# Optimization experiments

Measured on AMD Instinct MI355X. Metric: run time of the kernel, lower is better.

The kernel has to match this reference:

```python
import jax, jax.numpy as jnp
from jax import lax

D_MODEL = 1024
BATCH = 16
SEQ = 2048
DEPTH = 2

GRID_W = 64
CTX_LEN = 256
RET_HEADS = 4
RET_HEAD_DIM = 64
RET_WIDTH = RET_HEADS * RET_HEAD_DIM
RET_CHUNK = 128
ROPE_BASE = 10000.0
CONV_WIDTH = D_MODEL // 4
CONV_KERNEL = 31
GMLP_WIDTH = D_MODEL // 4
GMLP_GROUPS = 4
GMLP_CHUNK = 128
FNET_WIDTH = D_MODEL // 4
FNET_GROUPS = 4
N_BRANCH = 4
D_FF = ((8 * D_MODEL // 3 + 127) // 128) * 128
FFN_KERNEL = 3
EPS = 1e-6

RET_Q = 0
RET_K = RET_Q + RET_WIDTH
RET_V = RET_K + RET_WIDTH
RET_G = RET_V + RET_WIDTH
CONF_OFF = RET_G + RET_WIDTH
GMLP_OFF = CONF_OFF + 2 * CONV_WIDTH
FNET_OFF = GMLP_OFF + 2 * GMLP_WIDTH
GATE_OFF = FNET_OFF + FNET_WIDTH
IN_COLS = GATE_OFF + N_BRANCH * D_MODEL


def rms_norm(x, gain):
    xf = x.astype(jnp.float32)
    y = xf * lax.rsqrt(jnp.mean(xf * xf, axis=-1, keepdims=True) + EPS)
    return (y * gain.astype(jnp.float32)).astype(x.dtype)


def layer_norm(x, gain, bias):
    xf = x.astype(jnp.float32)
    xc = xf - jnp.mean(xf, axis=-1, keepdims=True)
    y = xc * lax.rsqrt(jnp.mean(xc * xc, axis=-1, keepdims=True) + EPS)
    return (y * gain.astype(jnp.float32) + bias.astype(jnp.float32)).astype(x.dtype)


def modulate(x, gain, shift, scale):
    return rms_norm(x, gain) * (1 + scale) + shift


def split_heads(t):
    return t.reshape(t.shape[0], t.shape[1], RET_HEADS, RET_HEAD_DIM)


def rotary(t, pos):
    half = t.shape[-1] // 2
    inv_freq = ROPE_BASE ** (-jnp.arange(half, dtype=jnp.float32) / half)
    ang = pos.astype(jnp.float32)[:, None] * inv_freq[None, :]
    cos = jnp.cos(ang)[None, :, None, :]
    sin = jnp.sin(ang)[None, :, None, :]
    tf = t.astype(jnp.float32)
    t1, t2 = tf[..., :half], tf[..., half:]
    return jnp.concatenate([t1 * cos - t2 * sin, t1 * sin + t2 * cos], axis=-1).astype(t.dtype)


def retention_q(proj, pos):
    return rotary(split_heads(proj[..., RET_Q:RET_K]), pos)


def retention_kv(kv_cols, pos):
    k = rotary(split_heads(kv_cols[..., :RET_WIDTH]), pos) * RET_HEAD_DIM ** -0.5
    v = split_heads(kv_cols[..., RET_WIDTH:])
    return k, v


def retention_scan(q, k, v, log_g, state0):
    B_, L, H, d = q.shape
    n_chunks = L // RET_CHUNK
    qc = q.reshape(B_, n_chunks, RET_CHUNK, H, d)
    kc = k.reshape(B_, n_chunks, RET_CHUNK, H, d)
    vc = v.reshape(B_, n_chunks, RET_CHUNK, H, d)
    idx = jnp.arange(RET_CHUNK, dtype=jnp.float32)
    diff = idx[:, None] - idx[None, :]
    decay_mask = jnp.where(diff >= 0, jnp.exp(log_g[:, None, None] * jnp.maximum(diff, 0.0)), 0.0)
    scores = jnp.einsum('bnihd,bnjhd->bnhij', qc, kc) * decay_mask
    intra = jnp.einsum('bnhij,bnjhd->bnihd', scores, vc)
    w_kv = jnp.exp(log_g[:, None] * (RET_CHUNK - 1 - idx)[None, :])
    kv = jnp.einsum('bnjhd,hj,bnjhe->bnhde', kc, w_kv, vc)
    chunk_decay = jnp.exp(log_g * RET_CHUNK)[None, :, None, None]

    def step(s, kv_n):
        return chunk_decay * s + kv_n, s

    _, prev = lax.scan(step, state0, jnp.moveaxis(kv, 1, 0))
    prev = jnp.moveaxis(prev, 0, 1)
    w_q = jnp.exp(log_g[:, None] * (idx + 1.0)[None, :])
    cross = jnp.einsum('bnihd,bnhde,hi->bnihe', qc, prev, w_q)
    return (intra + cross).reshape(B_, L, H, d)


def retention_final_state(k, v, log_g):
    L = k.shape[1]
    w = jnp.exp(log_g[:, None] * (L - 1 - jnp.arange(L, dtype=jnp.float32))[None, :])
    return jnp.einsum('blhd,hl,blhe->bhde', k, w, v)


def head_norm(o, gain):
    B_, L, H, d = o.shape
    of = o.astype(jnp.float32)
    oc = of - jnp.mean(of, axis=-1, keepdims=True)
    y = oc * lax.rsqrt(jnp.mean(oc * oc, axis=-1, keepdims=True) + EPS)
    return y.reshape(B_, L, H * d) * gain.astype(jnp.float32)


def depthwise_conv(x, w, b):
    nd = w.ndim - 1
    dn = {1: ('NWC', 'WIO', 'NWC'), 2: ('NHWC', 'HWIO', 'NHWC')}[nd]
    pad = [((kw - 1) // 2, (kw - 1) // 2) for kw in w.shape[:-1]]
    y = lax.conv_general_dilated(x, w[..., None, :], (1,) * nd, pad,
                                 dimension_numbers=dn, feature_group_count=x.shape[-1])
    return y + b


def conformer_conv(a, w_dw, b_dw, ln_g, ln_b, w_o):
    h = a[..., :CONV_WIDTH] * jax.nn.sigmoid(a[..., CONV_WIDTH:])
    h = depthwise_conv(h, w_dw, b_dw)
    h = jax.nn.silu(layer_norm(h, ln_g, ln_b))
    return h @ w_o


def spatial_gating(z, ln_g, ln_b, w_s, b_s, w_o):
    z = jax.nn.gelu(z, approximate=False)
    u, v = z[..., :GMLP_WIDTH], z[..., GMLP_WIDTH:]
    v = layer_norm(v, ln_g, ln_b)
    B_, L, _ = v.shape
    vc = v.reshape(B_, L // GMLP_CHUNK, GMLP_CHUNK, GMLP_GROUPS, GMLP_WIDTH // GMLP_GROUPS)
    sv = jnp.einsum('gij,bnjgc->bnigc', w_s, vc) + b_s.T[:, :, None]
    return (u * sv.reshape(B_, L, GMLP_WIDTH)) @ w_o


def fourier_mix(f, w_o):
    B_, L, _ = f.shape
    fg = f.astype(jnp.float32).reshape(B_, L, FNET_GROUPS, FNET_WIDTH // FNET_GROUPS)
    m = jnp.fft.fftn(fg, axes=(1, 3), norm='ortho').real
    return m.reshape(B_, L, FNET_WIDTH).astype(f.dtype) @ w_o


def token_mixers(proj, q, k, v, s_f, s_b, log_g, lp):
    o = retention_scan(q, k, v, log_g[0], s_f)
    o = o + retention_scan(q[:, ::-1], k[:, ::-1], v[:, ::-1], log_g[1], s_b)[:, ::-1]
    o = head_norm(o, lp['ret_gn']).astype(proj.dtype)
    ret = (jax.nn.silu(proj[..., RET_G:CONF_OFF]) * o) @ lp['w_ret_o']
    conf = conformer_conv(proj[..., CONF_OFF:GMLP_OFF], lp['conv_dw'], lp['conv_db'],
                          lp['conv_ln_g'], lp['conv_ln_b'], lp['w_conv_o'])
    gm = spatial_gating(proj[..., GMLP_OFF:FNET_OFF], lp['gmlp_ln_g'], lp['gmlp_ln_b'],
                        lp['gmlp_ws'], lp['gmlp_bs'], lp['w_gmlp_o'])
    fn = fourier_mix(proj[..., FNET_OFF:GATE_OFF], lp['w_fnet_o'])
    g = jax.nn.sigmoid(proj[..., GATE_OFF:] + lp['b_gate'])
    merged = (g[..., 0:D_MODEL] * ret + g[..., D_MODEL:2 * D_MODEL] * conf
              + g[..., 2 * D_MODEL:3 * D_MODEL] * gm + g[..., 3 * D_MODEL:] * fn)
    return merged @ lp['w_out']


def conv_ffn(h, w_up, dw, db, w_down, on_grid):
    up = h @ w_up
    a, b = up[..., :D_FF], up[..., D_FF:]
    if on_grid:
        B_, L, _ = a.shape
        rows = L // GRID_W
        a = depthwise_conv(a.reshape(B_, rows, GRID_W, D_FF), dw, db).reshape(B_, L, D_FF)
    else:
        a = depthwise_conv(a, dw[FFN_KERNEL // 2], db)
    return (jax.nn.silu(a) * b) @ w_down


def setup_inputs(seed: int = 0) -> dict:
    key = jax.random.key(seed)
    keys = iter(jax.random.split(key, 40))
    f32 = jnp.float32

    def nrm(shape, scale):
        return scale * jax.random.normal(next(keys), shape, f32)

    def ones_noisy(shape):
        return 1.0 + nrm(shape, 0.02)

    gamma0 = 1.0 - 2.0 ** (-5.0 - jnp.arange(RET_HEADS, dtype=f32))
    logit0 = jnp.log(gamma0) - jnp.log1p(-gamma0)
    return {
        'x': nrm((BATCH, SEQ, D_MODEL), 1.0),
        'c': nrm((BATCH, D_MODEL), 1.0),
        'ctx': nrm((BATCH, CTX_LEN, D_MODEL), 1.0),
        'c_ctx': nrm((D_MODEL,), 1.0),
        'w_ada': nrm((DEPTH, D_MODEL, 6 * D_MODEL), 0.5 * D_MODEL ** -0.5),
        'b_ada': nrm((DEPTH, 6 * D_MODEL), 0.02),
        'g_norm1': ones_noisy((DEPTH, D_MODEL)),
        'g_norm2': ones_noisy((DEPTH, D_MODEL)),
        'w_in': nrm((DEPTH, D_MODEL, IN_COLS), D_MODEL ** -0.5),
        'b_gate': nrm((DEPTH, N_BRANCH * D_MODEL), 0.02),
        'ret_decay': logit0 + nrm((DEPTH, 2, RET_HEADS), 0.1),
        'ret_gn': ones_noisy((DEPTH, RET_WIDTH)),
        'w_ret_o': nrm((DEPTH, RET_WIDTH, D_MODEL), RET_WIDTH ** -0.5),
        'conv_dw': nrm((DEPTH, CONV_KERNEL, CONV_WIDTH), CONV_KERNEL ** -0.5),
        'conv_db': nrm((DEPTH, CONV_WIDTH), 0.02),
        'conv_ln_g': ones_noisy((DEPTH, CONV_WIDTH)),
        'conv_ln_b': nrm((DEPTH, CONV_WIDTH), 0.02),
        'w_conv_o': nrm((DEPTH, CONV_WIDTH, D_MODEL), CONV_WIDTH ** -0.5),
        'gmlp_ln_g': ones_noisy((DEPTH, GMLP_WIDTH)),
        'gmlp_ln_b': nrm((DEPTH, GMLP_WIDTH), 0.02),
        'gmlp_ws': nrm((DEPTH, GMLP_GROUPS, GMLP_CHUNK, GMLP_CHUNK), GMLP_CHUNK ** -0.5),
        'gmlp_bs': ones_noisy((DEPTH, GMLP_GROUPS, GMLP_CHUNK)),
        'w_gmlp_o': nrm((DEPTH, GMLP_WIDTH, D_MODEL), GMLP_WIDTH ** -0.5),
        'w_fnet_o': nrm((DEPTH, FNET_WIDTH, D_MODEL), FNET_WIDTH ** -0.5),
        'w_out': nrm((DEPTH, D_MODEL, D_MODEL), D_MODEL ** -0.5),
        'w_ffn_up': nrm((DEPTH, D_MODEL, 2 * D_FF), D_MODEL ** -0.5),
        'ffn_dw': nrm((DEPTH, FFN_KERNEL, FFN_KERNEL, D_FF), 1.0 / FFN_KERNEL),
        'ffn_db': nrm((DEPTH, D_FF), 0.02),
        'w_ffn_down': nrm((DEPTH, D_FF, D_MODEL), D_FF ** -0.5),
        'g_final': ones_noisy((D_MODEL,)),
    }


def reference(x, c, ctx, c_ctx, w_ada, b_ada, g_norm1, g_norm2, w_in, b_gate, ret_decay, ret_gn,
              w_ret_o, conv_dw, conv_db, conv_ln_g, conv_ln_b, w_conv_o, gmlp_ln_g, gmlp_ln_b,
              gmlp_ws, gmlp_bs, w_gmlp_o, w_fnet_o, w_out, w_ffn_up, ffn_dw, ffn_db, w_ffn_down,
              g_final):
    B_, L, _ = x.shape
    n_ctx = ctx.shape[1]
    pos_ctx = jnp.arange(n_ctx, dtype=jnp.int32)
    pos_lat = n_ctx + jnp.arange(L, dtype=jnp.int32)
    xc = ctx
    for l in range(DEPTH):
        last = l == DEPTH - 1
        sh1, sc1, ga1, sh2, sc2, ga2 = jnp.split(jax.nn.silu(c) @ w_ada[l] + b_ada[l], 6, axis=-1)
        csh1, csc1, cga1, csh2, csc2, cga2 = jnp.split(jax.nn.silu(c_ctx) @ w_ada[l] + b_ada[l], 6, axis=-1)
        log_g = jax.nn.log_sigmoid(ret_decay[l].astype(jnp.float32))
        lp = dict(ret_gn=ret_gn[l], w_ret_o=w_ret_o[l], conv_dw=conv_dw[l], conv_db=conv_db[l],
                  conv_ln_g=conv_ln_g[l], conv_ln_b=conv_ln_b[l], w_conv_o=w_conv_o[l],
                  gmlp_ln_g=gmlp_ln_g[l], gmlp_ln_b=gmlp_ln_b[l], gmlp_ws=gmlp_ws[l],
                  gmlp_bs=gmlp_bs[l], w_gmlp_o=w_gmlp_o[l], w_fnet_o=w_fnet_o[l],
                  b_gate=b_gate[l], w_out=w_out[l])

        hc = modulate(xc, g_norm1[l], csh1, csc1)
        if last:
            k_c, v_c = retention_kv(hc @ w_in[l, :, RET_K:RET_G], pos_ctx)
        else:
            proj_c = hc @ w_in[l]
            k_c, v_c = retention_kv(proj_c[..., RET_K:RET_G], pos_ctx)
            zero = jnp.zeros((B_, RET_HEADS, RET_HEAD_DIM, RET_HEAD_DIM), jnp.float32)
            mix_c = token_mixers(proj_c, retention_q(proj_c, pos_ctx), k_c, v_c, zero, zero, log_g, lp)
        s_f = retention_final_state(k_c, v_c, log_g[0])
# ... rest of the reference not shown
```

## Files before the change

### kernel.hip

```cpp
#include <hip/hip_runtime.h>
#include <hip/hip_cooperative_groups.h>
#include <cstdio>
#include <cstdint>
namespace cg = cooperative_groups;

#define LAS __attribute__((address_space(3)))
typedef unsigned short bf16_t;
typedef short bf16x8 __attribute__((ext_vector_type(8)));
typedef float f32x4 __attribute__((ext_vector_type(4)));
typedef float f32x2 __attribute__((ext_vector_type(2)));
typedef unsigned u32x4 __attribute__((ext_vector_type(4)));
typedef unsigned u32x2 __attribute__((ext_vector_type(2)));

#ifndef ONE_LAUNCH
#define ONE_LAUNCH 1
#endif

constexpr int NTHREADS = 512, NWAVES = 8;
constexpr int NBLK = 256;
constexpr int D = 1024, NB = 16, SEQ = 2048, CTXL = 256, DFF = 2816;
constexpr int NCOLS = 6656;
constexpr int PMW = 2560, GTW = 4096, UPW = 5632;
constexpr int IN_COLS = 6400;
constexpr float EPS = 1e-6f;
// ... 356 lines not shown
            for (int m = 0; m < 4; ++m) {
                const int r0 = u.pm * 256 + ai * 128 + wr * 64 + m * 16;
                const float rs = rsv[ai * 4 + m];
                u32x4 wp[2];
#pragma unroll
                for (int bj = 0; bj < 2; ++bj) {
                    const f32x4 v0 = acc[ai][bj][m][0] * rs + sh[bj][0], v1 = acc[ai][bj][m][1] * rs + sh[bj][1];
                    wp[bj].x = cvt_pk_bf16(v0[0], v0[1]); wp[bj].y = cvt_pk_bf16(v0[2], v0[3]); wp[bj].z = cvt_pk_bf16(v1[0], v1[1]); wp[bj].w = cvt_pk_bf16(v1[2], v1[3]);
                }
                st_rows16x2(tb, PM + (size_t)r0 * PMW + ctile + wc * 32, PMW, fr, fq, wp[0], wp[1]);
            }
        return true;
    }
};
struct EpiUp {
    typedef pg8::NoPre Pre; static constexpr bool ZC = true;
    __device__ __forceinline__ Pre pre(const pg8::Unit&, int, int, int, int) const { return Pre{}; }
    static constexpr bool PERM = true; static constexpr int XST = 16;
    const float* ss; const float* shw; bf16_t* UP; int g;
    __device__ __forceinline__ void prefetch(const pg8::Unit& u, int wid, int lane, LAS unsigned char* shb) const {
        if (wid == 0) { const RowInfo ri = row_info(g, u.pm); __builtin_amdgcn_global_load_lds((const unsigned*)(shw + (size_t)ri.mi * UPW + u.pn * 256 + lane * 4), (LAS unsigned*)shb, 16, 0, 0); }
        else if (wid == 1) __builtin_amdgcn_global_load_lds((const unsigned*)(ss + u.pm * 256 + lane * 4), (LAS unsigned*)(shb + 1024), 16, 0, 0);
    }
    __device__ __forceinline__ bool operator()(f32x4 (&acc)[2][2][4][2], const pg8::Unit& u, int wr, int wc, int fr, int fq, LAS unsigned char* tb, const LAS unsigned char* shb, const Pre&) const {
        const int ctile = u.pn * 256, cb = wc * 32 + 8 * fq;
        f32x4 sh[2][2];
#pragma unroll
        for (int bj = 0; bj < 2; ++bj)
#pragma unroll
            for (int n = 0; n < 2; ++n) sh[bj][n] = *(const LAS f32x4*)(shb + (bj * 128 + cb + 4 * n) * 4);
        float rsv[8];
#pragma unroll
        for (int q = 0; q < 8; ++q) rsv[q] = __builtin_amdgcn_rsqf(*(const LAS float*)(shb + 1024 + ((q >> 2) * 128 + wr * 64 + (q & 3) * 16 + fr) * 4) * (1.0f / 1024.0f) + EPS);
#pragma unroll
        for (int ai = 0; ai < 2; ++ai)
#pragma unroll
            for (int m = 0; m < 4; ++m) {
                const int r = u.pm * 256 + ai * 128 + wr * 64 + m * 16 + fr;
                const float rs = rsv[ai * 4 + m];
                u32x4 w[2];
#pragma unroll
                for (int bj = 0; bj < 2; ++bj) {
                    const f32x4 v0 = acc[ai][bj][m][0] * rs + sh[bj][0], v1 = acc[ai][bj][m][1] * rs + sh[bj][1];
                    w[bj].x = cvt_pk_bf16(v0[0], v0[1]); w[bj].y = cvt_pk_bf16(v0[2], v0[3]); w[bj].z = cvt_pk_bf16(v1[0], v1[1]); w[bj].w = cvt_pk_bf16(v1[2], v1[3]);
                }
                st_rows16x2(tb, UP + (size_t)(r - fr) * UPW + ctile + wc * 32, UPW, fr, fq, w[0], w[1]);
            }
        return true;
    }
};
struct EpiResid {
    typedef pg8::NoPre Pre; static constexpr bool ZC = true;
    __device__ __forceinline__ Pre pre(const pg8::Unit&, int, int, int, int) const { return Pre{}; }
    static constexpr bool PERM = false; static constexpr int XST = 0;
    const float *xin_lat, *xin_ctx; float *xout_lat, *xout_ctx; const float* ga; const float* Gn; bf16_t* AP; float* ss; int g;
    __device__ __forceinline__ void prefetch(const pg8::Unit& u, int wid, int lane, LAS unsigned char* shb) const {
        if (wid == 0) { const RowInfo ri = row_info(g, u.pm); __builtin_amdgcn_global_load_lds((const unsigned*)(ga + (size_t)ri.mi * 6144 + u.pn * 256 + lane * 4), (LAS unsigned*)shb, 16, 0, 0); }
        else if (wid == 1 && Gn) { const RowInfo ri = row_info(g, u.pm); __builtin_amdgcn_global_load_lds((const unsigned*)(Gn + (size_t)ri.mi * 6144 + u.pn * 256 + lane * 4), (LAS unsigned*)(shb + 1024), 16, 0, 0); }
    }
    __device__ __forceinline__ bool operator()(f32x4 (&acc)[2][2][4][2], const pg8::Unit& u, int wr, int wc, int fr, int fq, LAS unsigned char* tb, const LAS unsigned char* shb, const Pre&) const {
        const RowInfo ri = row_info(g, u.pm);
        const float* xin = ri.is_ctx ? xin_ctx : xin_lat; float* xout = ri.is_ctx ? xout_ctx : xout_lat;
        const int l2 = fq * 16 + fr, r2 = l2 >> 2, q2 = l2 & 3;
        LAS unsigned char* wa = tb + 64 * fr + 16 * (fq ^ ((fr >> 2) & 3));
        const LAS unsigned char* ra = tb + 64 * r2 + 16 * (q2 ^ ((r2 >> 2) & 3));
        const int c0 = u.pn * 256 + wc * 32 + 4 * q2;
        const bool gnp = Gn != nullptr;
        const LAS unsigned char* gl = shb + (wc * 32 + 4 * q2) * 4;
        const size_t xbase = (ri.xrow0 + (size_t)(wr * 64 + r2)) * D + c0;
        const int rbase = u.pm * 256 + wr * 64 + r2;
        f32x4 xc[4], xn_[4];
#pragma unroll
        for (int q = 0; q < 4; ++q) xc[q] = *(const f32x4*)(xin + xbase + (q >> 1) * 128 + (q & 1) * 16);
#pragma unroll
        for (int st = 0; st < 8; ++st) {
            const int ai = st >> 2, m = st & 3;
            if (st < 7) { const int ai2 = (st + 1) >> 2, m2 = (st + 1) & 3; const size_t o2 = xbase + (size_t)(ai2 * 128 + m2 * 16) * D;
#pragma unroll
                for (int q = 0; q < 4; ++q) xn_[q] = *(const f32x4*)(xin + o2 + (q >> 1) * 128 + (q & 1) * 16); }
            asm volatile("" ::: "memory");
            const size_t xo = xbase + (size_t)(ai * 128 + m * 16) * D; const int r = rbase + ai * 128 + m * 16;
            float sq = 0.f;
#pragma unroll
            for (int q = 0; q < 4; ++q) { const int bj = q >> 1, n = q & 1;
                *(LAS f32x4*)wa = acc[ai][bj][m][n];
                const f32x4 at = *(const LAS f32x4*)ra;
                const f32x4 xv = xc[q] + *(const LAS f32x4*)(gl + (bj * 128 + n * 16) * 4) * at;
                *(f32x4*)(xout + xo + bj * 128 + n * 16) = xv;
                sq += (xv[0] * xv[0] + xv[1] * xv[1]) + (xv[2] * xv[2] + xv[3] * xv[3]);
                if (gnp) { const f32x4 a = xv * *(const LAS f32x4*)(gl + 1024 + (bj * 128 + n * 16) * 4); u32x2 w; w.x = cvt_pk_bf16(a[0], a[1]); w.y = cvt_pk_bf16(a[2], a[3]);
                    *(u32x2*)(AP + (size_t)r * D + c0 + bj * 128 + n * 16) = w; } }
            sq += dpp_mov<0xB1>(sq); sq += dpp_mov<0x4E>(sq);
            if (q2 == 0) atomicAdd(ss + r, sq);
            asm volatile("" ::: "memory");
#pragma unroll
            for (int q = 0; q < 4; ++q) xc[q] = xn_[q];
        }
        return true;
    }
};
struct EpiDft {
    typedef pg8::NoPre Pre; static constexpr bool ZC = true;
    __device__ __forceinline__ Pre pre(const pg8::Unit&, int, int, int, int) const { return Pre{}; }
    static constexpr bool PERM = true; static constexpr int XST = 0;
    bf16_t* S; int row_base, rows_per_seq; float scale;
    __device__ __forceinline__ void prefetch(const pg8::Unit&, int, int, LAS unsigned char*) const {}
    __device__ __forceinline__ bool operator()(f32x4 (&acc)[2][2][4][2], const pg8::Unit& u, int wr, int wc, int fr, int fq, LAS unsigned char* tb, const LAS unsigned char*, const Pre&) const {
        const int cb = wc * 32 + 8 * fq;
#pragma unroll
        for (int ai = 0; ai < 2; ++ai)
#pragma unroll
            for (int m = 0; m < 4; ++m) {
                const int r = row_base + u.pn * rows_per_seq + u.pm * 256 + ai * 128 + wr * 64 + m * 16 + fr;
#pragma unroll
                for (int bj = 0; bj < 2; ++bj) {
                    const f32x4 v0 = acc[ai][bj][m][0] * scale, v1 = acc[ai][bj][m][1] * scale;
                    u32x4 w; w.x = cvt_pk_bf16(v0[0], v0[1]); w.y = cvt_pk_bf16(v0[2], v0[3]); w.z = cvt_pk_bf16(v1[0], v1[1]); w.w = cvt_pk_bf16(v1[2], v1[3]);
                    st_rows16(tb, S + (size_t)(r - fr) * D + 768 + bj * 128 + wc * 32, D, fr, fq, w);
                }
            }
        return true;
    }
};
struct EpiMerge {
    static constexpr bool ZC = false;
    static constexpr bool PERM = true; static constexpr int NPQ = 4; static constexpr int XST = 2 * NPQ;
    const unsigned char* GT; bf16_t* MG;
    __device__ __forceinline__ void prefetch(const pg8::Unit&, int, int, LAS unsigned char*) const {}
    struct Pre { u32x2 ti[NPQ], tn[NPQ]; };
    __device__ __forceinline__ Pre pre(const pg8::Unit& u, int wr, int wc, int fr, int fq) const { Pre p_;
        const int i = u.seg, thr = ((wr * 4 + wc) * 64 + fq * 16 + fr) * 8;
        const unsigned char* gi = GT + (size_t)(u.pm * 16 + i * 4 + u.pn) * 16 * 4096 + thr;
        const unsigned char* gn = i < 3 ? gi + (size_t)4 * 16 * 4096 : gi;
#pragma unroll
        for (int q = 0; q < NPQ; ++q) { p_.ti[q] = *(const u32x2*)(gi + q * 4096); p_.tn[q] = *(const u32x2*)(gn + q * 4096); }
        return p_; }
    __device__ __forceinline__ bool operator()(f32x4 (&acc)[2][2][4][2], const pg8::Unit& u, int wr, int wc, int fr, int fq, LAS unsigned char* tb, const LAS unsigned char*, const Pre& p_) const {
        __builtin_amdgcn_s_waitcnt(0x0F78);
        const int cb = u.pn * 256 + wc * 32 + 8 * fq, i = u.seg;
        const int thr = ((wr * 4 + wc) * 64 + fq * 16 + fr) * 8;
        const unsigned char* gi = GT + (size_t)(u.pm * 16 + i * 4 + u.pn) * 16 * 4096 + thr;
        const unsigned char* gn = i < 3 ? gi + (size_t)4 * 16 * 4096 : gi;
        u32x2 ti[16], tn[16];
#pragma unroll
        for (int q = 0; q < 16; ++q) { if (q < NPQ) { ti[q] = p_.ti[q]; tn[q] = p_.tn[q]; } else { ti[q] = *(const u32x2*)(gi + q * 4096); tn[q] = *(const u32x2*)(gn + q * 4096); } }
        const unsigned last = i == 3 ? 0xffffffffu : 0u;
#pragma unroll
        for (int q = 0; q < 16; ++q) { const int ai = q >> 3, m = (q >> 1) & 3, bj = q & 1;
            f32x4 fa, fb;
// ... 173 lines not shown
#pragma unroll
                for (int q = 0; q < 8; ++q) { const int ch = 4 * (t0 + q) + gq;
                    const bf16x8 a0 = *(const LAS bf16x8*)(shb + c * 2048 + ((ch ^ (c & 7)) << 4)), a1 = *(const LAS bf16x8*)(shb + (16 + c) * 2048 + ((ch ^ (c & 7)) << 4));
                    acc0 = mfma16(a0, bfr[q], acc0); acc1 = mfma16(a1, bfr[q], acc1); }
            }
            const int n = nb16 * 16 + c;
#pragma unroll
            for (int r = 0; r < 4; ++r) dst[(size_t)(4 * gq + r) * ncol + n] = acc0[r];
            if (gq == 0) dst[(size_t)16 * ncol + n] = acc1[0];
        }
    }
    __syncthreads();
}

__device__ __forceinline__ void phase_g0(const KP& p, int g, int b0, int nb) {
    int tid = p.tid_; asm volatile("" : "+v"(tid)); const int wave = tid >> 6, lane = tid & 63;
    if (p.bx_ < b0 || p.bx_ >= b0 + nb) return;
    const int gw = (p.bx_ - b0) * NWAVES + wave, NGW = nb * NWAVES;
    const float* mod = (const float*)(p.ws + OFF_MOD);
    bf16_t* AP = (bf16_t*)(p.ws + ap_off(g)); float* ss = (float*)(p.ws + ssa_off(g));
    const int nrows = g == 0 ? R : R_LAT;
    for (int r0 = gw; r0 < nrows; r0 += 2 * NGW) {
        f32x4 v[2][4], gg[2][4]; int rr[2]; bool ok[2];
#pragma unroll
        for (int h = 0; h < 2; ++h) { rr[h] = r0 + h * NGW; ok[h] = rr[h] < nrows; const int r = ok[h] ? rr[h] : r0;
            const RowInfo ri = row_info(g, r >> 8);
            const float* xr = (ri.is_ctx ? p.in(I_ctx) : p.in(I_x)) + (ri.xrow0 + (size_t)(r & 255)) * D;
            const float* G1 = mod + (size_t)ri.mi * 6144 + 1024;
#pragma unroll
            for (int j = 0; j < 4; ++j) { v[h][j] = *(const f32x4*)(xr + j * 256 + lane * 4); gg[h][j] = *(const f32x4*)(G1 + j * 256 + lane * 4); } }
#pragma unroll
        for (int h = 0; h < 2; ++h) { if (!ok[h]) continue; const int r = rr[h];
            float s_ = 0.f;
#pragma unroll
            for (int j = 0; j < 4; ++j) { const f32x4 x = v[h][j];
                s_ += (x[0] * x[0] + x[1] * x[1]) + (x[2] * x[2] + x[3] * x[3]);
                const f32x4 a = x * gg[h][j]; u32x2 w; w.x = cvt_pk_bf16(a[0], a[1]); w.y = cvt_pk_bf16(a[2], a[3]);
                *(u32x2*)(AP + (size_t)r * D + j * 256 + lane * 4) = w; }
            s_ = wave_sum(s_, lane);
            if (lane == 0) ss[r] = s_; }
    }
}

__device__ __forceinline__ void phase_final(const KP& p, int g, int b0, int nb) {
    int tid = p.tid_; asm volatile("" : "+v"(tid)); const int wave = tid >> 6, lane = tid & 63;
    if (p.bx_ < b0 || p.bx_ >= b0 + nb) return;
    const int gw = (p.bx_ - b0) * NWAVES + wave, NGW = nb * NWAVES;
    const float* ss = (const float*)(p.ws + ssa_off(g));
    const f32x4 gf0 = *(const f32x4*)(p.in(I_g_final) + lane * 4), gf1 = *(const f32x4*)(p.in(I_g_final) + 256 + lane * 4), gf2 = *(const f32x4*)(p.in(I_g_final) + 512 + lane * 4), gf3 = *(const f32x4*)(p.in(I_g_final) + 768 + lane * 4);
    for (int r0 = gw; r0 < R_LAT; r0 += 2 * NGW) {
        f32x4 v[2][4]; float sv[2];
#pragma unroll
        for (int h = 0; h < 2; ++h) { const int r = (r0 + h * NGW < R_LAT) ? r0 + h * NGW : r0; sv[h] = ss[r];
            const float* xr = p.out + ((size_t)g * R_LAT + r) * D;
#pragma unroll
            for (int j = 0; j < 4; ++j) v[h][j] = *(const f32x4*)(xr + j * 256 + lane * 4); }
#pragma unroll
        for (int h = 0; h < 2; ++h) { const int r = r0 + h * NGW; if (r >= R_LAT) continue;
            const float rs = __builtin_amdgcn_rsqf(sv[h] * (1.0f / 1024.0f) + EPS);
            float* xr = p.out + ((size_t)g * R_LAT + r) * D;
            *(f32x4*)(xr + lane * 4) = v[h][0] * rs * gf0; *(f32x4*)(xr + 256 + lane * 4) = v[h][1] * rs * gf1;
            *(f32x4*)(xr + 512 + lane * 4) = v[h][2] * rs * gf2; *(f32x4*)(xr + 768 + lane * 4) = v[h][3] * rs * gf3; }
    }
}

struct ChunkInfo { int row0, pos0, h; };
__device__ __forceinline__ ChunkInfo chunk_info(int item) {
    ChunkInfo ci;
    if (item < N_KV_LAT) { const int gb = item >> 6, ch = item & 15; ci.h = (item >> 4) & 3; ci.row0 = gb * SEQ + ch * 128; ci.pos0 = CTXL + ch * 128; }
    else { const int it2 = item - N_KV_LAT, gb = it2 >> 3, ch = it2 & 1; ci.h = (it2 >> 1) & 3; ci.row0 = R_LAT + gb * CTXL + ch * 128; ci.pos0 = ch * 128; }
    return ci;
}
__device__ __forceinline__ void load_chunk_f32(const int tid, const bf16_t* PM, int row0, int col0, LAS float* dst, int st) {
#pragma unroll
    for (int q = 0; q < 2; ++q) { const int idx = tid + q * NTHREADS, row = idx >> 3, cc = idx & 7; float f[8];
        unpack8(*(const u32x4*)(PM + (size_t)(row0 + row) * PMW + col0 + cc * 8), f);
        *(LAS f32x4*)(dst + row * st + cc * 8) = (f32x4){f[0], f[1], f[2], f[3]}; *(LAS f32x4*)(dst + row * st + cc * 8 + 4) = (f32x4){f[4], f[5], f[6], f[7]}; }
}
__device__ __forceinline__ void rotary_lds(const int tid, LAS float* buf, int st, int pos0, const float* rc, const float* rsn, float scale) {
#pragma unroll
    for (int q = 0; q < 8; ++q) { const int pidx = tid + q * NTHREADS, row = pidx >> 5, i = pidx & 31;
        const float c = rc[(pos0 + row) * 32 + i], s = rsn[(pos0 + row) * 32 + i];
        const float t1 = buf[row * st + i], t2 = buf[row * st + i + 32];
        buf[row * st + i] = (t1 * c - t2 * s) * scale; buf[row * st + i + 32] = (t1 * s + t2 * c) * scale; }
}

__device__ __forceinline__ void ret_kv_item(const KP& p, LAS unsigned char* lds, int l, int item) {
    int tid = p.tid_; asm volatile("" : "+v"(tid));
    const bf16_t* PM = (const bf16_t*)(p.ws + OFF_BIG);
    const float* rc = (const float*)(p.ws + OFF_ROPE); const float* rsn = rc + 2304 * 32;
    const float* logg = (const float*)(p.ws + OFF_LOGG) + l * 8;
    LAS unsigned char* KfT = lds;
    LAS unsigned char* KbT = lds + 16384;
    LAS unsigned char* Vt = lds + 32768;
    const ChunkInfo ci = chunk_info(item);
    __syncthreads();
    {
        const int row = tid >> 2, pc = tid & 3, pos = ci.pos0 + row;
        const bf16_t* src = PM + (size_t)(ci.row0 + row) * PMW + ci.h * 64;
        const float lgf = logg[ci.h], lgb = logg[4 + ci.h];
        const float wf = 0.125f * __expf(lgf * (float)(127 - row)), wb = 0.125f * __expf(lgb * (float)row);
        float cs[8], sn[8], t1[8], t2[8];
        { const f32x4 c0 = *(const f32x4*)(rc + pos * 32 + pc * 8), c1 = *(const f32x4*)(rc + pos * 32 + pc * 8 + 4), s0 = *(const f32x4*)(rsn + pos * 32 + pc * 8), s1 = *(const f32x4*)(rsn + pos * 32 + pc * 8 + 4);
#pragma unroll
          for (int j = 0; j < 4; ++j) { cs[j] = c0[j]; cs[4 + j] = c1[j]; sn[j] = s0[j]; sn[4 + j] = s1[j]; } }
        unpack8(*(const u32x4*)(src + 256 + pc * 8), t1); unpack8(*(const u32x4*)(src + 256 + 32 + pc * 8), t2);
        const int jo = (row & 7) * 2, jc = row >> 3;
#pragma unroll
        for (int j = 0; j < 8; ++j) {
// ... 402 lines not shown
__device__ __forceinline__ unsigned mod_off(int l) { return (unsigned)OFF_MOD + (unsigned)l * (unsigned)(17 * 6144 * 4); }

__device__ __forceinline__ void ph_l1(const KP& p, LAS unsigned char* lds, int g, int l) {
    unsigned char* ws = p.ws; const bool ctx_full = (g == 0 && l == 0);
    pg8::TileSched S{}; S.G = NBLK; S.c = p.bx_; S.nseg = 1;
    S.n1M = NLT; S.n1N = NCOLS / 256; S.n2M = g == 0 ? NCT : 0; S.n2N = ctx_full ? NCOLS / 256 : 2; S.pn2_0 = ctx_full ? 0 : 1;
    S.A = ap_off(g); S.B = (unsigned)(wl_off(l) + (unsigned)W_IN); S.a_tstep = (unsigned)256 * D * 2; S.b_tstep = (unsigned)256 * D * 2;
    EpiWin E{(const float*)(ws + ssa_off(g)), (const float*)(ws + (unsigned)OFF_SHW1 + (unsigned)l * (unsigned)(17 * NCOLS * 4)), p.in(I_b_gate) + (size_t)l * GTW, (bf16_t*)(ws + OFF_BIG), (bf16_t*)(ws + OFF_GT), g};
    pg8::gemm_phase(lds, p.ws, p.tid_, D, D, D, true, S, E);
}
__device__ __forceinline__ void ph_l2(const KP& p, LAS unsigned char* lds, int g, int l) {
    const bool ctx_full = (g == 0 && l == 0); const int G = NBLK;
    const int n_kv = g == 0 ? N_KV : N_KV_LAT, n_conf = (ctx_full ? R : R_LAT) / 32, n_gm = (ctx_full ? R : R_LAT) / 128, n_fn = GB * 4 * 16 + (ctx_full ? NB * 4 * 2 : 0);
    const int total = n_kv + n_conf + n_gm + n_fn;
    { float* ssB = (float*)(p.ws + ssb_off(g)); for (int i = p.bx_ * NTHREADS + p.tid_; i < R; i += G * NTHREADS) ssB[i] = 0.f; }
    const int bx = p.bx_, n_small = total - n_gm, nb2 = G - n_gm, head = (nb2 > 0 && 7 * nb2 < n_small) ? 7 * nb2 : 0;
#define L2_SMALL(t_) do { int t = (t_); if (t < n_kv) ret_kv_item(p, lds, l, t); else if ((t -= n_kv) < n_fn) fnet_t_item(p, lds, t); else conf_item(p, lds, l, t - n_fn); } while (0)
    if (bx < n_gm) gmlp_item(p, lds, l, bx);
    else if (head) { for (int r7 = 0; r7 < 7; ++r7) L2_SMALL(r7 * nb2 + (bx - n_gm)); }
    for (int t2 = head + bx; t2 < n_small; t2 += G) L2_SMALL(t2);
#undef L2_SMALL
    __syncthreads();
}
__device__ __forceinline__ void ph_l3(const KP& p, LAS unsigned char* lds, int g, int l) {
    unsigned char* ws = p.ws; const bool ctx_full = (g == 0 && l == 0); const int G = NBLK, bx = p.bx_;
    const int nd = 64 + (ctx_full ? NB : 0);
    if (bx < nd) {
        const bool isc = bx >= 64;
        const int Kd = isc ? CTXL : SEQ;
        pg8::TileSched S{}; S.G = G; S.nseg = 1;
        S.n1M = isc ? 1 : 8; S.n1N = isc ? NB : GB; S.c = isc ? bx - 64 : bx;
        S.A = (unsigned)((isc ? OFF_DC : OFF_DM)); S.B = (unsigned)((isc ? OFF_PQTC : OFF_PQT)); S.a_tstep = (unsigned)256 * Kd * 2; S.b_tstep = (unsigned)256 * Kd * 2;
        EpiDft E{(bf16_t*)(ws + OFF_S), isc ? R_LAT : 0, Kd, isc ? 0.0625f : 0.02209708691207961f};
        pg8::gemm_phase(lds, p.ws, p.tid_, Kd, Kd, Kd, true, S, E);
    } else {
        const int n = ctx_full ? N_KV : N_KV_LAT;
        for (int it = bx - nd; it < n; it += G - nd) ret_out_item(p, lds, g, l, it);
        __syncthreads();
    }
}
__device__ __forceinline__ void ph_l5(const KP& p, LAS unsigned char* lds, int g, int l) {
    unsigned char* ws = p.ws; const bool ctx_full = (g == 0 && l == 0);
    pg8::TileSched S{}; S.G = NBLK; S.c = p.bx_; S.nseg = 4;
    S.n1M = NLT; S.n1N = 4; S.n2M = ctx_full ? NCT : 0; S.n2N = 4;
    S.A = (unsigned)(OFF_S); S.B = (unsigned)(wl_off(l) + (unsigned)W_O); S.a_tstep = (unsigned)256 * D * 2; S.b_tstep = (unsigned)256 * 256 * 2; S.a_segstep = (unsigned)256 * 2; S.b_segstep = (unsigned)1024 * 256 * 2;
    EpiMerge E{(const unsigned char*)(ws + OFF_GT), (bf16_t*)(ws + OFF_BIG)};
    pg8::gemm_phase(lds, p.ws, p.tid_, 256, D, 256, true, S, E);
}
__device__ __forceinline__ void ph_l6(const KP& p, LAS unsigned char* lds, int g, int l) {
    unsigned char* ws = p.ws; const bool ctx_full = (g == 0 && l == 0);
    pg8::TileSched S{}; S.G = NBLK; S.c = p.bx_; S.nseg = 1;
    S.n1M = NLT; S.n1N = 4; S.n2M = ctx_full ? NCT : 0; S.n2N = 4;
    S.A = (unsigned)(OFF_BIG); S.B = (unsigned)(wl_off(l) + (unsigned)W_OUT); S.a_tstep = (unsigned)256 * D * 2; S.b_tstep = (unsigned)256 * D * 2;
    EpiResid E{l == 0 ? p.in(I_x) : (const float*)p.out, l == 0 ? p.in(I_ctx) : (const float*)(ws + OFF_XC), p.out, (float*)(ws + OFF_XC),
               (const float*)(ws + mod_off(l) + 2 * 4096), (const float*)(ws + mod_off(l) + 4 * 4096), (bf16_t*)(ws + ap_off(g)), (float*)(ws + ssb_off(g)), g};
    pg8::gemm_phase(lds, p.ws, p.tid_, D, D, D, false, S, E);
}
__device__ __forceinline__ void ph_l7(const KP& p, LAS unsigned char* lds, int g, int l) {
    unsigned char* ws = p.ws; const bool ctx_full = (g == 0 && l == 0);
    pg8::TileSched S{}; S.G = NBLK; S.c = p.bx_; S.nseg = 1;
    S.n1M = NLT; S.n1N = UPW / 256; S.n2M = ctx_full ? NCT : 0; S.n2N = UPW / 256;
    S.A = ap_off(g); S.B = (unsigned)(wl_off(l) + (unsigned)W_UP); S.a_tstep = (unsigned)256 * D * 2; S.b_tstep = (unsigned)256 * D * 2;
    EpiUp E{(const float*)(ws + ssb_off(g)), (const float*)(ws + (unsigned)OFF_SHW2 + (unsigned)l * (unsigned)(17 * UPW * 4)), (bf16_t*)(ws + OFF_BIG), g};
    pg8::gemm_phase(lds, p.ws, p.tid_, D, D, D, true, S, E);
}
__device__ __forceinline__ void ph_l9(const KP& p, LAS unsigned char* lds, int g, int l, int which = 0) {
    unsigned char* ws = p.ws; const bool ctx_full = (g == 0 && l == 0);
    pg8::TileSched S{}; S.G = NBLK; S.c = p.bx_; S.nseg = 1;
    S.n1M = which == 2 ? 0 : NLT; S.n1N = 4; S.n2M = (ctx_full && which != 1) ? NCT : 0; S.n2N = 4;
    if (which == 2) S.pm2_x = NLT;
    S.A = (unsigned)OFF_BIG + (unsigned)DFF * 2u; S.B = (unsigned)(wl_off(l) + (unsigned)W_DN); S.a_tstep = (unsigned)256 * UPW * 2; S.b_tstep = (unsigned)256 * DFF * 2;
    EpiResid E{p.out, (const float*)(ws + OFF_XC), p.out, (float*)(ws + OFF_XC), (const float*)(ws + mod_off(l) + 5 * 4096),
               l == 0 ? (const float*)(ws + mod_off(1) + 4096) : nullptr, (bf16_t*)(ws + ap_off(g)), (float*)(ws + ssa_off(g)), g};
    pg8::gemm_phase(lds, p.ws, p.tid_, DFF, UPW, DFF, false, S, E);
}

__global__ void __launch_bounds__(NTHREADS) mega(KArgs a) {
    extern __shared__ __attribute__((aligned(16))) unsigned char lds_raw[];
    LAS unsigned char* lds = (LAS unsigned char*)lds_raw;
    volatile LAS unsigned* misc = (volatile LAS unsigned*)(lds + MISC_OFF);
    if (threadIdx.x < 64) misc[threadIdx.x] = 0u;
    if (threadIdx.x < 30) { const unsigned long long v = (unsigned long long)a.in[threadIdx.x]; LAS unsigned* t = (LAS unsigned*)(lds + PTAB_OFF) + 2 * threadIdx.x; t[0] = (unsigned)v; t[1] = (unsigned)(v >> 32); }
    __syncthreads();
    const int wid_s = __builtin_amdgcn_readfirstlane((int)(threadIdx.x >> 6));
    cg::grid_group grid = cg::this_grid();
    XcdBarrier xb = xcd_barrier_post((unsigned*)(a.ws + OFF_BAR), misc + 8);
    grid.sync();
#define MK_Q() KP q; { int w_ = wid_s, b_ = blockIdx.x; unsigned z_ = 0u; asm volatile("" : "+s"(w_), "+s"(b_), "+s"(z_)); int t_ = (w_ << 6) | (int)__builtin_amdgcn_mbcnt_hi(~0u, __builtin_amdgcn_mbcnt_lo(~0u, z_)); asm volatile("" : "+v"(t_)); q.tid_ = t_; q.bx_ = b_; q.ws = a.ws + z_; q.out = a.out + z_; q.ldsb = lds; q.ptab = lds + PTAB_OFF + z_; }
#define PHASE(call) do { MK_Q(); call; xcd_barrier(xb); } while (0)
    PHASE(phase_prep_a(q, lds));
    PHASE(phase_prep_b(q));
    PHASE(phase_prep_c(q, lds, 0, 1, 0, NBLK); phase_g0(q, 0, 0, NBLK));
    for (int g = 0; g < NG; ++g) {
        for (int l = 0; l < 2; ++l) {
            { MK_Q(); ph_l1(q, lds, g, l); }
            PHASE(if (g == 0 && l == 0) weight_prep(q, lds, 1, 2, 32, NBLK - 32);
                  if (g == 1 && l == 0) phase_final(q, 0, 128, NBLK - 128));
            if (DUP_LP == 1) PHASE(ph_l1(q, lds, g, l));
            PHASE(ph_l2(q, lds, g, l));
            if (DUP_LP == 2) PHASE(ph_l2(q, lds, g, l));
            PHASE(ph_l3(q, lds, g, l));
            if (DUP_LP == 3) PHASE(ph_l3(q, lds, g, l));
            PHASE(ph_l5(q, lds, g, l); if (g == 0 && l == 0) phase_prep_c(q, lds, 1, 2, 64, NBLK - 64));
            if (DUP_LP == 5) PHASE(ph_l5(q, lds, g, l));
            PHASE(ph_l6(q, lds, g, l); if (g == 0 && l == 0) phase_g0(q, 1, 64, NBLK - 64));
            PHASE(ph_l7(q, lds, g, l));
            if (DUP_LP == 7) PHASE(ph_l7(q, lds, g, l));
            if (g == 0 && l == 0) {
                PHASE(phase_ffn_conv(q, g, l, 1 | 4, 0, NBLK, 1));
                PHASE(ph_l9(q, lds, g, l, 2); phase_ffn_conv(q, g, l, 2, 64, NBLK - 64, 4));
                PHASE(ph_l9(q, lds, g, l, 1));
            } else {
                PHASE(phase_ffn_conv(q, g, l, 1 | 2, 0, NBLK, 1));
                PHASE(ph_l9(q, lds, g, l));
            }
        }
        if (g == NG - 1) { MK_Q(); phase_final(q, g, 0, NBLK); }
    }
#undef PHASE
#undef MK_Q
}

extern "C" void kernel_launch(void* const* d_in, const int* in_sizes, int n_in, void* d_out, int out_size, void* d_ws, size_t ws_size, hipStream_t stream) {
    static int grid = 0;
    if (grid == 0) {
        int dev = 0, cus = 0, per_cu = 0;
        (void)hipGetDevice(&dev);
// ... 15 lines not shown
```

Measured before the change: 3.562 ms.

## Store residual stream in bf16 inside the output buffer, read it back in epilogues

The residual epilogue now keeps the running hidden state as bf16 in the upper half of each fp32 output row instead of as full fp32, and the next residual epilogue and the final norm read it from there. Each epilogue thread now handles eight contiguous columns per fragment, and the GEMM is called with the permuted-layout flag so it lines up. This roughly halves residual read/write traffic in the out-projection and FFN-down epilogues. The cost is bf16 rounding of the residual stream between layers, which can hurt accuracy.

Result: faster. 3.482 ms (-2.2%).

```diff
diff --git a/kernel.hip b/kernel.hip
--- a/kernel.hip
+++ b/kernel.hip
@@ -432,49 +432,61 @@
 struct EpiResid {
     typedef pg8::NoPre Pre; static constexpr bool ZC = true;
     __device__ __forceinline__ Pre pre(const pg8::Unit&, int, int, int, int) const { return Pre{}; }
-    static constexpr bool PERM = false; static constexpr int XST = 0;
-    const float *xin_lat, *xin_ctx; float *xout_lat, *xout_ctx; const float* ga; const float* Gn; bf16_t* AP; float* ss; int g;
+    static constexpr bool PERM = true; static constexpr int XST = 0;
+    static constexpr int XS = 2048, XH = 1024;
+    const float *x32_lat, *x32_ctx; bf16_t *xb_lat, *xb_ctx; const float* ga; const float* Gn; bf16_t* AP; float* ss; int g;
     __device__ __forceinline__ void prefetch(const pg8::Unit& u, int wid, int lane, LAS unsigned char* shb) const {
         if (wid == 0) { const RowInfo ri = row_info(g, u.pm); __builtin_amdgcn_global_load_lds((const unsigned*)(ga + (size_t)ri.mi * 6144 + u.pn * 256 + lane * 4), (LAS unsigned*)shb, 16, 0, 0); }
         else if (wid == 1 && Gn) { const RowInfo ri = row_info(g, u.pm); __builtin_amdgcn_global_load_lds((const unsigned*)(Gn + (size_t)ri.mi * 6144 + u.pn * 256 + lane * 4), (LAS unsigned*)(shb + 1024), 16, 0, 0); }
     }
     __device__ __forceinline__ bool operator()(f32x4 (&acc)[2][2][4][2], const pg8::Unit& u, int wr, int wc, int fr, int fq, LAS unsigned char* tb, const LAS unsigned char* shb, const Pre&) const {
         const RowInfo ri = row_info(g, u.pm);
-        const float* xin = ri.is_ctx ? xin_ctx : xin_lat; float* xout = ri.is_ctx ? xout_ctx : xout_lat;
+        const float* x32 = ri.is_ctx ? x32_ctx : x32_lat; bf16_t* xb = ri.is_ctx ? xb_ctx : xb_lat;
+        const bool in32 = x32 != nullptr, gnp = Gn != nullptr;
         const int l2 = fq * 16 + fr, r2 = l2 >> 2, q2 = l2 & 3;
         LAS unsigned char* wa = tb + 64 * fr + 16 * (fq ^ ((fr >> 2) & 3));
         const LAS unsigned char* ra = tb + 64 * r2 + 16 * (q2 ^ ((r2 >> 2) & 3));
-        const int c0 = u.pn * 256 + wc * 32 + 4 * q2;
-        const bool gnp = Gn != nullptr;
-        const LAS unsigned char* gl = shb + (wc * 32 + 4 * q2) * 4;
-        const size_t xbase = (ri.xrow0 + (size_t)(wr * 64 + r2)) * D + c0;
+        const int c0 = u.pn * 256 + wc * 32 + 8 * q2;
+        const LAS unsigned char* gl = shb + (wc * 32 + 8 * q2) * 4;
+        const size_t xrow = ri.xrow0 + (size_t)(wr * 64 + r2);
         const int rbase = u.pm * 256 + wr * 64 + r2;
-        f32x4 xc[4], xn_[4];
-#pragma unroll
-        for (int q = 0; q < 4; ++q) xc[q] = *(const f32x4*)(xin + xbase + (q >> 1) * 128 + (q & 1) * 16);
+        f32x4 xc[2][2], xn_[2][2];
+#pragma unroll
+        for (int bj = 0; bj < 2; ++bj) {
+            if (in32) { xc[bj][0] = *(const f32x4*)(x32 + xrow * D + c0 + bj * 128); xc[bj][1] = *(const f32x4*)(x32 + xrow * D + c0 + bj * 128 + 4); }
+            else { const u32x4 t = *(const u32x4*)(xb + xrow * XS + XH + c0 + bj * 128); xc[bj][0] = (f32x4){__uint_as_float(t.x), __uint_as_float(t.y), __uint_as_float(t.z), __uint_as_float(t.w)}; } }
 #pragma unroll
         for (int st = 0; st < 8; ++st) {
             const int ai = st >> 2, m = st & 3;
-            if (st < 7) { const int ai2 = (st + 1) >> 2, m2 = (st + 1) & 3; const size_t o2 = xbase + (size_t)(ai2 * 128 + m2 * 16) * D;
-#pragma unroll
-                for (int q = 0; q < 4; ++q) xn_[q] = *(const f32x4*)(xin + o2 + (q >> 1) * 128 + (q & 1) * 16); }
+            if (st < 7) { const int ai2 = (st + 1) >> 2, m2 = (st + 1) & 3; const size_t xr2 = xrow + (size_t)(ai2 * 128 + m2 * 16);
+#pragma unroll
+                for (int bj = 0; bj < 2; ++bj) {
+                    if (in32) { xn_[bj][0] = *(const f32x4*)(x32 + xr2 * D + c0 + bj * 128); xn_[bj][1] = *(const f32x4*)(x32 + xr2 * D + c0 + bj * 128 + 4); }
+                    else { const u32x4 t = *(const u32x4*)(xb + xr2 * XS + XH + c0 + bj * 128); xn_[bj][0] = (f32x4){__uint_as_float(t.x), __uint_as_float(t.y), __uint_as_float(t.z), __uint_as_float(t.w)}; } } }
             asm volatile("" ::: "memory");
-            const size_t xo = xbase + (size_t)(ai * 128 + m * 16) * D; const int r = rbase + ai * 128 + m * 16;
+            const size_t xr = xrow + (size_t)(ai * 128 + m * 16); const int r = rbase + ai * 128 + m * 16;
             float sq = 0.f;
 #pragma unroll
-            for (int q = 0; q < 4; ++q) { const int bj = q >> 1, n = q & 1;
-                *(LAS f32x4*)wa = acc[ai][bj][m][n];
-                const f32x4 at = *(const LAS f32x4*)ra;
-                const f32x4 xv = xc[q] + *(const LAS f32x4*)(gl + (bj * 128 + n * 16) * 4) * at;
-                *(f32x4*)(xout + xo + bj * 128 + n * 16) = xv;
-                sq += (xv[0] * xv[0] + xv[1] * xv[1]) + (xv[2] * xv[2] + xv[3] * xv[3]);
-                if (gnp) { const f32x4 a = xv * *(const LAS f32x4*)(gl + 1024 + (bj * 128 + n * 16) * 4); u32x2 w; w.x = cvt_pk_bf16(a[0], a[1]); w.y = cvt_pk_bf16(a[2], a[3]);
-                    *(u32x2*)(AP + (size_t)r * D + c0 + bj * 128 + n * 16) = w; } }
+            for (int bj = 0; bj < 2; ++bj) {
+                *(LAS f32x4*)wa = acc[ai][bj][m][0]; *(LAS f32x4*)(wa + TB2_DELTA) = acc[ai][bj][m][1];
+                const f32x4 at0 = *(const LAS f32x4*)ra, at1 = *(const LAS f32x4*)(ra + TB2_DELTA);
+                f32x4 x0, x1;
+                if (in32) { x0 = xc[bj][0]; x1 = xc[bj][1]; }
+                else { const f32x4 t = xc[bj][0]; const unsigned t0 = __float_as_uint(t[0]), t1 = __float_as_uint(t[1]), t2 = __float_as_uint(t[2]), t3 = __float_as_uint(t[3]);
+                    x0 = (f32x4){__uint_as_float(t0 << 16), __uint_as_float(t0 & 0xffff0000u), __uint_as_float(t1 << 16), __uint_as_float(t1 & 0xffff0000u)};
+                    x1 = (f32x4){__uint_as_float(t2 << 16), __uint_as_float(t2 & 0xffff0000u), __uint_as_float(t3 << 16), __uint_as_float(t3 & 0xffff0000u)}; }
+                const f32x4 v0 = x0 + *(const LAS f32x4*)(gl + bj * 512) * at0, v1 = x1 + *(const LAS f32x4*)(gl + bj * 512 + 16) * at1;
+                u32x4 w; w.x = cvt_pk_bf16(v0[0], v0[1]); w.y = cvt_pk_bf16(v0[2], v0[3]); w.z = cvt_pk_bf16(v1[0], v1[1]); w.w = cvt_pk_bf16(v1[2], v1[3]);
+                *(u32x4*)(xb + xr * XS + XH + c0 + bj * 128) = w;
+                sq += ((v0[0] * v0[0] + v0[1] * v0[1]) + (v0[2] * v0[2] + v0[3] * v0[3])) + ((v1[0] * v1[0] + v1[1] * v1[1]) + (v1[2] * v1[2] + v1[3] * v1[3]));
+                if (gnp) { const f32x4 a0 = v0 * *(const LAS f32x4*)(gl + 1024 + bj * 512), a1 = v1 * *(const LAS f32x4*)(gl + 1024 + bj * 512 + 16);
+                    u32x4 wA; wA.x = cvt_pk_bf16(a0[0], a0[1]); wA.y = cvt_pk_bf16(a0[2], a0[3]); wA.z = cvt_pk_bf16(a1[0], a1[1]); wA.w = cvt_pk_bf16(a1[2], a1[3]);
+                    *(u32x4*)(AP + (size_t)r * D + c0 + bj * 128) = wA; } }
             sq += dpp_mov<0xB1>(sq); sq += dpp_mov<0x4E>(sq);
             if (q2 == 0) atomicAdd(ss + r, sq);
             asm volatile("" ::: "memory");
 #pragma unroll
-            for (int q = 0; q < 4; ++q) xc[q] = xn_[q];
+            for (int bj = 0; bj < 2; ++bj) { xc[bj][0] = xn_[bj][0]; xc[bj][1] = xn_[bj][1]; }
         }
         return true;
     }
@@ -754,9 +766,11 @@
         f32x4 v[2][4]; float sv[2];
 #pragma unroll
         for (int h = 0; h < 2; ++h) { const int r = (r0 + h * NGW < R_LAT) ? r0 + h * NGW : r0; sv[h] = ss[r];
-            const float* xr = p.out + ((size_t)g * R_LAT + r) * D;
-#pragma unroll
-            for (int j = 0; j < 4; ++j) v[h][j] = *(const f32x4*)(xr + j * 256 + lane * 4); }
+            const bf16_t* xr = (const bf16_t*)p.out + ((size_t)g * R_LAT + r) * 2048 + 1024;
+#pragma unroll
+            for (int j = 0; j < 4; ++j) { const u32x2 t = *(const u32x2*)(xr + j * 256 + lane * 4);
+                v[h][j] = (f32x4){__uint_as_float(t.x << 16), __uint_as_float(t.x & 0xffff0000u), __uint_as_float(t.y << 16), __uint_as_float(t.y & 0xffff0000u)}; } }
+        asm volatile("s_waitcnt vmcnt(0)" ::: "memory");
 #pragma unroll
         for (int h = 0; h < 2; ++h) { const int r = r0 + h * NGW; if (r >= R_LAT) continue;
             const float rs = __builtin_amdgcn_rsqf(sv[h] * (1.0f / 1024.0f) + EPS);
@@ -1265,9 +1279,9 @@
     pg8::TileSched S{}; S.G = NBLK; S.c = p.bx_; S.nseg = 1;
     S.n1M = NLT; S.n1N = 4; S.n2M = ctx_full ? NCT : 0; S.n2N = 4;
     S.A = (unsigned)(OFF_BIG); S.B = (unsigned)(wl_off(l) + (unsigned)W_OUT); S.a_tstep = (unsigned)256 * D * 2; S.b_tstep = (unsigned)256 * D * 2;
-    EpiResid E{l == 0 ? p.in(I_x) : (const float*)p.out, l == 0 ? p.in(I_ctx) : (const float*)(ws + OFF_XC), p.out, (float*)(ws + OFF_XC),
+    EpiResid E{l == 0 ? p.in(I_x) : nullptr, l == 0 ? p.in(I_ctx) : nullptr, (bf16_t*)p.out, (bf16_t*)(ws + OFF_XC),
                (const float*)(ws + mod_off(l) + 2 * 4096), (const float*)(ws + mod_off(l) + 4 * 4096), (bf16_t*)(ws + ap_off(g)), (float*)(ws + ssb_off(g)), g};
-    pg8::gemm_phase(lds, p.ws, p.tid_, D, D, D, false, S, E);
+    pg8::gemm_phase(lds, p.ws, p.tid_, D, D, D, true, S, E);
 }
 __device__ __forceinline__ void ph_l7(const KP& p, LAS unsigned char* lds, int g, int l) {
     unsigned char* ws = p.ws; const bool ctx_full = (g == 0 && l == 0);
@@ -1283,9 +1297,9 @@
     S.n1M = which == 2 ? 0 : NLT; S.n1N = 4; S.n2M = (ctx_full && which != 1) ? NCT : 0; S.n2N = 4;
     if (which == 2) S.pm2_x = NLT;
     S.A = (unsigned)OFF_BIG + (unsigned)DFF * 2u; S.B = (unsigned)(wl_off(l) + (unsigned)W_DN); S.a_tstep = (unsigned)256 * UPW * 2; S.b_tstep = (unsigned)256 * DFF * 2;
-    EpiResid E{p.out, (const float*)(ws + OFF_XC), p.out, (float*)(ws + OFF_XC), (const float*)(ws + mod_off(l) + 5 * 4096),
+    EpiResid E{nullptr, nullptr, (bf16_t*)p.out, (bf16_t*)(ws + OFF_XC), (const float*)(ws + mod_off(l) + 5 * 4096),
                l == 0 ? (const float*)(ws + mod_off(1) + 4096) : nullptr, (bf16_t*)(ws + ap_off(g)), (float*)(ws + ssa_off(g)), g};
-    pg8::gemm_phase(lds, p.ws, p.tid_, DFF, UPW, DFF, false, S, E);
+    pg8::gemm_phase(lds, p.ws, p.tid_, DFF, UPW, DFF, true, S, E);
 }
 
 __global__ void __launch_bounds__(NTHREADS) mega(KArgs a) {
```
